# Optimization experiments

Hardware: AMD Instinct MI355X
Metric: run time of the kernel (lower is better)

The kernel has to match this reference:

```python
import math
import jax, jax.numpy as jnp
from jax import lax
import numpy as np

D_MODEL = 1024
BATCH = 2
SEQ = 16384
DEPTH = 2

CTX_LEN = 256
GRID_W = 64
EPS = 1e-6
HEAD_DIM = 64
ATTN_Q_HEADS = 8
ATTN_KV_HEADS = 2
ATTN_GROUP = ATTN_Q_HEADS // ATTN_KV_HEADS
ATTN_Q_DIM = ATTN_Q_HEADS * HEAD_DIM
ATTN_KV_DIM = ATTN_KV_HEADS * HEAD_DIM
WINDOW = 128
BLOCK = 128
ROPE_BASE = 10000.0
GDN_HEADS = 4
GDN_DK = 128
GDN_DV = 128
GDN_QK_DIM = GDN_HEADS * GDN_DK
GDN_V_DIM = GDN_HEADS * GDN_DV
GDN_CONV = 3
CHUNK = 64
HY_SPLITS = (ATTN_Q_DIM, ATTN_KV_DIM, ATTN_KV_DIM, 2 * GDN_QK_DIM + GDN_V_DIM, GDN_V_DIM, 2 * GDN_HEADS, 2 * GDN_HEADS)
HY_IN = sum(HY_SPLITS)
MIX_WIDTH = ATTN_Q_DIM + GDN_V_DIM
SC_CONV = 3
FFN_HIDDEN = -(-8 * D_MODEL // (3 * 256)) * 256


def rms_norm(x, g):
    xf = x.astype(jnp.float32)
    y = xf * lax.rsqrt(jnp.mean(xf * xf, axis=-1, keepdims=True) + EPS)
    return (y * g.astype(jnp.float32)).astype(x.dtype)


def l2_normalize(x):
    return x * lax.rsqrt(jnp.sum(x * x, axis=-1, keepdims=True) + EPS)


def modulate(h, shift, scale):
    return h * (1 + scale) + shift


def ada_params(cond, w, b):
    return jnp.split(jax.nn.silu(cond) @ w + b, 6, axis=-1)


def centred_depthwise_conv(x, w):
    pad = w.shape[0] // 2
    return lax.conv_general_dilated(x, w[:, None, :].astype(x.dtype), window_strides=(1,), padding=[(pad, pad)],
                                    dimension_numbers=('NWC', 'WIO', 'NWC'), feature_group_count=x.shape[-1])


def axial_rope(length):
    rows = length // GRID_W
    row = jnp.broadcast_to(jnp.arange(rows)[:, None], (rows, GRID_W)).reshape(length).astype(jnp.float32)
    col = jnp.broadcast_to(jnp.arange(GRID_W)[None, :], (rows, GRID_W)).reshape(length).astype(jnp.float32)
    n_freq = HEAD_DIM // 4
    inv_freq = ROPE_BASE ** (-jnp.arange(n_freq, dtype=jnp.float32) / n_freq)
    ang = jnp.concatenate([row[:, None] * inv_freq, col[:, None] * inv_freq], axis=-1)
    return jnp.cos(ang), jnp.sin(ang)


def apply_rope(x, cos, sin):
    half = HEAD_DIM // 2
    xf = x.astype(jnp.float32)
    x1, x2 = xf[..., :half], xf[..., half:]
    cs, sn = cos[None, :, None, :], sin[None, :, None, :]
    return jnp.concatenate([x1 * cs - x2 * sn, x2 * cs + x1 * sn], axis=-1).astype(x.dtype)


def windowed_attention(q, k, v, k_ctx, v_ctx, sink_logit):
    B, L = q.shape[:2]
    n_blocks = L // BLOCK
    span = BLOCK + 2 * WINDOW
    scale = HEAD_DIM ** -0.5
    pad = ((0, 0), (WINDOW, WINDOW), (0, 0), (0, 0))
    kp, vp = jnp.pad(k, pad), jnp.pad(v, pad)
    rel = jnp.arange(span)[None, :] - WINDOW - jnp.arange(BLOCK)[:, None]
    in_band = jnp.abs(rel) <= WINDOW
    s_sink = jnp.broadcast_to(sink_logit[None, :, :, None, None], (B, ATTN_KV_HEADS, ATTN_GROUP, BLOCK, 1))

    def one_block(blk):
        start = blk * BLOCK
        qb = lax.dynamic_slice_in_dim(q, start, BLOCK, axis=1)
        kb = lax.dynamic_slice_in_dim(kp, start, span, axis=1)
        vb = lax.dynamic_slice_in_dim(vp, start, span, axis=1)
        key_pos = start - WINDOW + jnp.arange(span)
        valid = in_band & ((key_pos >= 0) & (key_pos < L))[None, :]
        s_loc = jnp.einsum('bnkgd,bmkd->bkgnm', qb, kb).astype(jnp.float32) * scale
        s_loc = jnp.where(valid, s_loc, -jnp.inf)
        s_ctx = jnp.einsum('bnkgd,bckd->bkgnc', qb, k_ctx).astype(jnp.float32) * scale
        p = jax.nn.softmax(jnp.concatenate([s_loc, s_ctx, s_sink], axis=-1), axis=-1).astype(v.dtype)
        return (jnp.einsum('bkgnm,bmkd->bnkgd', p[..., :span], vb)
                + jnp.einsum('bkgnc,bckd->bnkgd', p[..., span:-1], v_ctx))

    out = lax.map(one_block, jnp.arange(n_blocks))
    return jnp.moveaxis(out, 0, 1).reshape(B, L, ATTN_Q_DIM)


def context_attention(q_ctx, k_ctx, v_ctx, sink_logit):
    B, Lc = q_ctx.shape[:2]
    s = jnp.einsum('bnkgd,bckd->bkgnc', q_ctx, k_ctx).astype(jnp.float32) * HEAD_DIM ** -0.5
    s_sink = jnp.broadcast_to(sink_logit[None, :, :, None, None], s.shape[:-1] + (1,))
    p = jax.nn.softmax(jnp.concatenate([s, s_sink], axis=-1), axis=-1).astype(v_ctx.dtype)
    return jnp.einsum('bkgnc,bckd->bnkgd', p[..., :-1], v_ctx).reshape(B, Lc, ATTN_Q_DIM)


def gated_delta_chunked(q, k, v, g, beta, state0):
    B, H, L, dk = q.shape
    dv = v.shape[-1]
    n = L // CHUNK
    q = q.reshape(B, H, n, CHUNK, dk)
    k = k.reshape(B, H, n, CHUNK, dk)
    v = v.reshape(B, H, n, CHUNK, dv)
    g = jnp.cumsum(g.reshape(B, H, n, CHUNK), axis=-1)
    beta = beta.reshape(B, H, n, CHUNK)
    row = jnp.arange(CHUNK)[:, None]
    col = jnp.arange(CHUNK)[None, :]
    decay = jnp.exp(jnp.where(row >= col, g[..., :, None] - g[..., None, :], -jnp.inf))
    k_beta = k * beta[..., None]
    strict = jnp.where(row > col, jnp.einsum('bhncd,bhnsd->bhncs', k_beta, k) * decay, 0.0)
    eye = jnp.broadcast_to(jnp.eye(CHUNK, dtype=q.dtype), strict.shape)
    t_mat = lax.linalg.triangular_solve(eye + strict, eye, left_side=True, lower=True, unit_diagonal=True)
    u = jnp.einsum('bhncs,bhnse->bhnce', t_mat, v * beta[..., None])
    w = jnp.einsum('bhncs,bhnsd->bhncd', t_mat, k_beta * jnp.exp(g)[..., None])
    qk = jnp.einsum('bhncd,bhnsd->bhncs', q, k) * decay
    q_g = q * jnp.exp(g)[..., None]
    g_last = g[..., -1]
    k_tail = k * jnp.exp(g_last[..., None] - g)[..., None]

    def step(S, xs):
        u_c, w_c, qk_c, qg_c, kt_c, gl_c = xs
        v_new = u_c - jnp.einsum('bhcd,bhde->bhce', w_c, S)
        o_c = jnp.einsum('bhcd,bhde->bhce', qg_c, S) + jnp.einsum('bhcs,bhse->bhce', qk_c, v_new)
        S = S * jnp.exp(gl_c)[..., None, None] + jnp.einsum('bhcd,bhce->bhde', kt_c, v_new)
        return S, o_c

    xs = tuple(jnp.moveaxis(t, 2, 0) for t in (u, w, qk, q_g, k_tail, g_last))
    S, o = lax.scan(step, state0, xs)
    return jnp.moveaxis(o, 0, 2).reshape(B, H, L, dv), S


def gdn_prepare(qkv, a_proj, b_proj, conv_w, a_log, dt_bias):
    B, L, _ = qkv.shape
    qkv = jax.nn.silu(centred_depthwise_conv(qkv, conv_w)).astype(jnp.float32)
    q, k, v = jnp.split(qkv, [GDN_QK_DIM, 2 * GDN_QK_DIM], axis=-1)
    q = l2_normalize(q.reshape(B, L, GDN_HEADS, GDN_DK).transpose(0, 2, 1, 3)) * GDN_DK ** -0.5
    k = l2_normalize(k.reshape(B, L, GDN_HEADS, GDN_DK).transpose(0, 2, 1, 3))
    v = v.reshape(B, L, GDN_HEADS, GDN_DV).transpose(0, 2, 1, 3)
    a = a_proj.astype(jnp.float32).reshape(B, L, 2, GDN_HEADS)
    b = b_proj.astype(jnp.float32).reshape(B, L, 2, GDN_HEADS)
    g = -jnp.exp(a_log.astype(jnp.float32)) * jax.nn.softplus(a + dt_bias.astype(jnp.float32))
    beta = jax.nn.sigmoid(b)
    return q, k, v, g.transpose(2, 0, 3, 1), beta.transpose(2, 0, 3, 1)


def bidirectional_gdn(lat, ctx):
    q, k, v, g, beta = lat
    qc, kc, vc, gc, bc = ctx
    zero = jnp.zeros((q.shape[0], GDN_HEADS, GDN_DK, GDN_DV), jnp.float32)
    rev = lambda t: jnp.flip(t, axis=2)
    oc_f, s_f = gated_delta_chunked(qc, kc, vc, gc[0], bc[0], zero)
    o_f, _ = gated_delta_chunked(q, k, v, g[0], beta[0], s_f)
    oc_b, s_b = gated_delta_chunked(rev(qc), rev(kc), rev(vc), rev(gc[1]), rev(bc[1]), zero)
    o_b, _ = gated_delta_chunked(rev(q), rev(k), rev(v), rev(g[1]), rev(beta[1]), s_b)
    return o_f + rev(o_b), oc_f + rev(oc_b)


def gdn_output(o, z, norm_g):
    B, H, L, dv = o.shape
    o = rms_norm(o.transpose(0, 2, 1, 3), norm_g)
    gate = jax.nn.silu(z.astype(jnp.float32)).reshape(B, L, H, dv)
    return (o * gate).reshape(B, L, H * dv).astype(z.dtype)


def split_hybrid(p):
    idx = np.cumsum(HY_SPLITS)[:-1].tolist()
    return jnp.split(p, idx, axis=-1)


def attn_gdn_mixer(h, hc, w_in, w_out, sink, conv_w, a_log, dt_bias, norm_g, ctx_needed):
    B, L, _ = h.shape
    Lc = hc.shape[1]
    q, k, v, qkv, z, a, b = split_hybrid(h @ w_in)
    qc, kc, vc, qkv_c, z_c, a_c, b_c = split_hybrid(hc @ w_in)
    cos, sin = axial_rope(L)
    q = apply_rope(q.reshape(B, L, ATTN_Q_HEADS, HEAD_DIM), cos, sin).reshape(B, L, ATTN_KV_HEADS, ATTN_GROUP, HEAD_DIM)
    k = apply_rope(k.reshape(B, L, ATTN_KV_HEADS, HEAD_DIM), cos, sin)
    v = v.reshape(B, L, ATTN_KV_HEADS, HEAD_DIM)
    kc = kc.reshape(B, Lc, ATTN_KV_HEADS, HEAD_DIM)
    vc = vc.reshape(B, Lc, ATTN_KV_HEADS, HEAD_DIM)
    sink_logit = sink.reshape(ATTN_KV_HEADS, ATTN_GROUP).astype(jnp.float32)
    attn_out = windowed_attention(q, k, v, kc, vc, sink_logit)
    o, oc = bidirectional_gdn(gdn_prepare(qkv, a, b, conv_w, a_log, dt_bias),
                              gdn_prepare(qkv_c, a_c, b_c, conv_w, a_log, dt_bias))
    y = jnp.concatenate([attn_out, gdn_output(o, z, norm_g)], axis=-1) @ w_out
    if not ctx_needed:
        return y, None
    attn_c = context_attention(qc.reshape(B, Lc, ATTN_KV_HEADS, ATTN_GROUP, HEAD_DIM), kc, vc, sink_logit)
    yc = jnp.concatenate([attn_c, gdn_output(oc, z_c, norm_g)], axis=-1) @ w_out
    return y, yc


def short_conv_mixer(h, w_in, conv_w, w_out):
    b_gate, c_gate, u = jnp.split(h @ w_in, 3, axis=-1)
    return (b_gate * centred_depthwise_conv(c_gate * u, conv_w)) @ w_out


def swiglu(h, w_gate, w_up, w_down):
    return (jax.nn.silu(h @ w_gate) * (h @ w_up)) @ w_down


def setup_inputs(seed: int = 0) -> dict:
    key = jax.random.key(seed)
    ks = jax.random.split(key, 24)
    f32 = jnp.float32
    d = D_MODEL
    n_even = (DEPTH + 1) // 2
    n_odd = DEPTH // 2
    normal = lambda k, shape, s: jax.random.normal(k, shape, f32) * s
    gain = lambda k, shape: 1.0 + 0.02 * jax.random.normal(k, shape, f32)
    dt = jnp.exp(jax.random.uniform(ks[15], (n_even, 2, GDN_HEADS), f32, math.log(1e-3), math.log(1e-1)))
    return {
        'x': normal(ks[0], (BATCH, SEQ, d), 1.0),
        'c': normal(ks[1], (BATCH, d), 1.0),
        'ctx': normal(ks[2], (BATCH, CTX_LEN, d), 1.0),
        'c_ctx': normal(ks[3], (d,), 1.0),
        'ada_w': normal(ks[4], (DEPTH, d, 6 * d), 0.5 * d ** -0.5),
        'ada_b': normal(ks[5], (DEPTH, 6 * d), 0.01),
        'pre_mix_g': gain(ks[6], (DEPTH, d)),
        'post_mix_g': gain(ks[7], (DEPTH, d)),
# ... rest of the reference not shown
```

## Files before the change

### kernel.hip

```cpp
#include <hip/hip_runtime.h>
#include <hip/hip_cooperative_groups.h>
#include <cstdio>
#include <cstdint>
namespace cg = cooperative_groups;

__device__ __forceinline__ int tidx() { int t = (int)threadIdx.x; asm volatile("" : "+v"(t)); return t & 511; }
namespace pg8 {
#define PG8_LAS __attribute__((address_space(3)))
typedef unsigned short bf16_t;
typedef short bf16x8 __attribute__((ext_vector_type(8)));
typedef float f32x4 __attribute__((ext_vector_type(4)));
typedef unsigned u32x4 __attribute__((ext_vector_type(4)));
constexpr int BM = 256, BK = 64, HALF = 128, HTB = HALF * BK * 2  , STAGE_BYTES = 8 * HTB, NXCD = 8, WGM = 8;

__host__ __device__ __forceinline__ int lds_byte(int r, int c) { const int st = (r >> 4) * 2 + (c >> 5), rr = r & 15, cc = c & 31, ob = rr * 64 + cc * 2; return st * 1024 + (ob ^ (((ob >> 9) & 1) << 5)); }
__host__ __device__ __forceinline__ void stage_rc(int b, int& R, int& C) { const int st = b / 1024, sb = b % 1024, swz = sb ^ (((sb >> 9) & 1) << 5); R = (st >> 1) * 16 + swz / 64; C = (st & 1) * 32 + (swz % 64) / 2; }
__host__ __device__ __forceinline__ int perm32(int rho) { const int n = rho >> 4, i = rho & 15; return 8 * (i >> 2) + 4 * n + (i & 3); }

struct Unit { int pm, pn; };
struct Gemm { const bf16_t* A; const bf16_t* Bt; int M, N, K; };

struct StaticOrder {
    int nM, nN, nwg, G, c;
    __host__ __device__ void init(int M, int N, int G_, int c_) { nM = M / BM; nN = N / BM; nwg = nM * nN; G = G_; c = c_; }
// ... 417 lines not shown
        for (int part = 0; part < 3; ++part) { const bf16_t* p = P + (size_t)r0 * PG_LD + part * 512 + lane * 8;
            xc[part] = *(const u32x4*)p; xp[part] = t0 > 0 ? *(const u32x4*)(p - PG_LD) : zero4; xn[part] = t0 + 1 < len ? *(const u32x4*)(p + PG_LD) : zero4; }
        for (int i = 0; i < 16; ++i) {
            const int row = r0 + i, t = t0 + i;
#pragma unroll
            for (int part = 0; part < 3; ++part) xnn[part] = (i < 15 && t + 2 < len) ? *(const u32x4*)(P + (size_t)(row + 2) * PG_LD + part * 512 + lane * 8) : zero4;
#pragma unroll
            for (int part = 0; part < 3; ++part) {
                float fc[8], fp[8], fn[8]; unpack8(xc[part], fc); unpack8(xp[part], fp); unpack8(xn[part], fn);
                float y[8]; float ss = 0.f;
#pragma unroll
                for (int e = 0; e < 8; ++e) { const float cv = w0[part][e] * fp[e] + w1[part][e] * fc[e] + w2[part][e] * fn[e]; y[e] = siluf(cv); ss += y[e] * y[e]; }
                if (part < 2) {
                    ss += __shfl_xor(ss, 1); ss += __shfl_xor(ss, 2); ss += __shfl_xor(ss, 4); ss += __shfl_xor(ss, 8);
                    const float r = rsqrtf(ss + EPS) * (part == 0 ? 0.08838834764831845f : 1.f);
#pragma unroll
                    for (int e = 0; e < 8; ++e) y[e] *= r;
                }
                bf16_t* dst = (part == 0 ? QN : part == 1 ? KN : VN) + (size_t)row * 512 + lane * 8;
                *(u32x4*)dst = pack8(y);
            }
#pragma unroll
            for (int part = 0; part < 3; ++part) { xp[part] = xc[part]; xc[part] = xn[part]; xn[part] = xnn[part]; }
        }
    }
}

constexpr int AT_QS = 0, AT_KS = 36864, AT_VT = AT_KS + 320 * 144, AT_VT_STRIDE = 656, AT_ROPE = AT_VT + 64 * 656;
static_assert(AT_ROPE + 32768 <= LDS_BYTES, "attention LDS map");
constexpr int N_ATT_UNITS = 1024;
DI int vt_pos(int i) { return (i & ~31) + ((i >> 2) & 3) * 8 + ((i >> 4) & 1) * 4 + (i & 3); }
DI void attn_load_kv(const Args& a, char* smem, const bf16_t* P, long grow0, int tpos0, int tlen, int nrows, int kvh, bool rope) {
    const int tid = tidx();
    const float2* R = (const float2*)(smem + AT_ROPE);
    u32x4 ka[3], kb[3], vv[5];
#pragma unroll
    for (int it = 0; it < 3; ++it) { const int idx = tid + it * 512, i = idx >> 2, q = idx & 3, t = tpos0 + i; const bool ok = idx < nrows * 4 && t >= 0 && t < tlen;
        ka[it] = (u32x4){0u, 0u, 0u, 0u}; kb[it] = (u32x4){0u, 0u, 0u, 0u};
        if (ok) { const bf16_t* p = P + (grow0 + i) * ATT_LD + 512 + kvh * 64 + q * 8; ka[it] = *(const u32x4*)p; kb[it] = *(const u32x4*)(p + 32); } }
#pragma unroll
    for (int it = 0; it < 5; ++it) { const int idx = tid + it * 512, q = idx / nrows, i = idx - q * nrows, t = tpos0 + i; const bool ok = idx < nrows * 8 && t >= 0 && t < tlen;
        vv[it] = (u32x4){0u, 0u, 0u, 0u};
        if (ok) vv[it] = *(const u32x4*)(P + (grow0 + i) * ATT_LD + 640 + kvh * 64 + q * 8); }
#pragma unroll
    for (int it = 0; it < 3; ++it) { const int idx = tid + it * 512, i = idx >> 2, q = idx & 3, t = tpos0 + i;
        if (idx < nrows * 4) {
            float x1[8], x2[8]; unpack8(ka[it], x1); unpack8(kb[it], x2);
            if (rope && t >= 0 && t < tlen) { const int pp = (q < 2) ? (t >> 6) : (t & 63); const float2* rp = R + pp * 16 + (q & 1) * 8;
#pragma unroll
                for (int e = 0; e < 8; ++e) { const float2 cs = rp[e]; const float o1 = x1[e] * cs.x - x2[e] * cs.y, o2 = x2[e] * cs.x + x1[e] * cs.y; x1[e] = o1; x2[e] = o2; } }
            *(u32x4*)(smem + AT_KS + i * 144 + q * 16) = pack8(x1);
            *(u32x4*)(smem + AT_KS + i * 144 + 64 + q * 16) = pack8(x2); } }
#pragma unroll
    for (int it = 0; it < 5; ++it) { const int idx = tid + it * 512, q = idx / nrows, i = idx - q * nrows;
        if (idx < nrows * 8) { const u32x4 v = vv[it];
            bf16_t* vt = (bf16_t*)(smem + AT_VT) + vt_pos(i); const int d0 = q * 8;
            vt[(d0 + 0) * 328] = (bf16_t)(v.x & 0xffff); vt[(d0 + 1) * 328] = (bf16_t)(v.x >> 16);
            vt[(d0 + 2) * 328] = (bf16_t)(v.y & 0xffff); vt[(d0 + 3) * 328] = (bf16_t)(v.y >> 16);
            vt[(d0 + 4) * 328] = (bf16_t)(v.z & 0xffff); vt[(d0 + 5) * 328] = (bf16_t)(v.z >> 16);
            vt[(d0 + 6) * 328] = (bf16_t)(v.w & 0xffff); vt[(d0 + 7) * 328] = (bf16_t)(v.w >> 16); } }
}
DI void attn_unit(const Args& a, char* smem, int u) {
    const int b = u >> 9, kvh = (u >> 8) & 1, qb = u & 255, q0 = qb * 64;
    const int tid = tidx(), lane = tid & 63, wid = tid >> 6, fr = lane & 15, fq = lane >> 4;
    const bf16_t* P = (const bf16_t*)((const unsigned char*)a.out + OUT_ATT);
    const float2* R = (const float2*)(smem + AT_ROPE);
    bf16_t* MIX = (bf16_t*)(a.ws + OFF_H);
    constexpr float QSCALE = 0.125f * 1.4426950408889634f;
#pragma unroll
    for (int it = 0; it < 2; ++it) { const int idx = tid + it * 512, hr = idx >> 2, q = idx & 3, g = hr >> 6, r = hr & 63; const int t = q0 + r;
      const bf16_t* p = P + ((size_t)b * SEQL + t) * ATT_LD + (kvh * 4 + g) * 64 + q * 8; float x1[8], x2[8];
      unpack8(*(const u32x4*)p, x1); unpack8(*(const u32x4*)(p + 32), x2);
      const int pp = (q < 2) ? (t >> 6) : (t & 63); const float2* rp = R + pp * 16 + (q & 1) * 8;
#pragma unroll
      for (int e = 0; e < 8; ++e) { const float2 cs = rp[e]; const float o1 = (x1[e] * cs.x - x2[e] * cs.y) * QSCALE, o2 = (x2[e] * cs.x + x1[e] * cs.y) * QSCALE; x1[e] = o1; x2[e] = o2; }
      *(u32x4*)(smem + AT_QS + hr * 144 + q * 16) = pack8(x1); *(u32x4*)(smem + AT_QS + hr * 144 + 64 + q * 16) = pack8(x2); }
    const int g = wid >> 1, qs = wid & 1, hq = kvh * 4 + g;
    const int qi0 = q0 + qs * 32 + fr;
    float m_run[2], l_run[2];
    m_run[0] = m_run[1] = a.attn_sink[hq] * 1.4426950408889634f; l_run[0] = l_run[1] = (fq == 0) ? 1.f : 0.f;
    f32x4 O[2][4];
#pragma unroll
    for (int j = 0; j < 2; ++j)
#pragma unroll
        for (int dt = 0; dt < 4; ++dt) O[j][dt] = (f32x4){0.f, 0.f, 0.f, 0.f};
    bf16x8 Qf[2][2];
#pragma unroll
    for (int pass = 0; pass < 2; ++pass) {
        if (pass == 0) attn_load_kv(a, smem, P, (long)b * SEQL + q0 - 128, q0 - 128, SEQL, 320, kvh, true);
        else attn_load_kv(a, smem, P, (long)NLAT + b * CTXL, 0, CTXL, 256, kvh, false);
        __syncthreads();
        if (pass == 0) {
#pragma unroll
            for (int j = 0; j < 2; ++j) { const char* qp = smem + AT_QS + (g * 64 + qs * 32 + j * 16 + fr) * 144 + fq * 16; Qf[j][0] = ldf16(qp); Qf[j][1] = ldf16(qp + 64); } }
        const int ngrp = pass == 0 ? 5 : 4;
#pragma unroll 1
        for (int kk = 0; kk < ngrp; ++kk) {
            f32x4 sc[2][4];
            { const char* kp = smem + AT_KS + (kk * 64 + fr) * 144 + fq * 16;
#pragma unroll
              for (int kt = 0; kt < 4; ++kt) { const bf16x8 k0 = ldf16(kp + kt * 16 * 144), k1 = ldf16(kp + kt * 16 * 144 + 64);
#pragma unroll
                  for (int j = 0; j < 2; ++j) { f32x4 z = {0.f, 0.f, 0.f, 0.f}; z = mfma16(k0, Qf[j][0], z); sc[j][kt] = mfma16(k1, Qf[j][1], z); } } }
            const int kbase = q0 - 128 + kk * 64;
            const bool need_mask = pass == 0 && (kk == 0 || kk == 4 || kbase < 0 || kbase + 64 > SEQL);
            if (need_mask) {
#pragma unroll
                for (int j = 0; j < 2; ++j) { const int qi = qi0 + j * 16;
#pragma unroll
                    for (int kt = 0; kt < 4; ++kt)
#pragma unroll
                        for (int r = 0; r < 4; ++r) { const int k = kbase + kt * 16 + fq * 4 + r; const bool v = k >= 0 && k < SEQL && (qi - k) <= 128 && (k - qi) <= 128; sc[j][kt][r] = v ? sc[j][kt][r] : -1e30f; } }
            }
            bf16x8 Pb[2][2];
#pragma unroll
            for (int j = 0; j < 2; ++j) {
                float mx = m_run[j];
#pragma unroll
                for (int kt = 0; kt < 4; ++kt) mx = fmaxf(fmaxf(mx, fmaxf(sc[j][kt][0], sc[j][kt][1])), fmaxf(sc[j][kt][2], sc[j][kt][3]));
                mx = fmaxf(mx, __shfl_xor(mx, 16)); mx = fmaxf(mx, __shfl_xor(mx, 32));
                const float alpha = __builtin_amdgcn_exp2f(m_run[j] - mx); m_run[j] = mx;
                float ps = 0.f;
#pragma unroll
                for (int kt = 0; kt < 4; ++kt)
#pragma unroll
                    for (int r = 0; r < 4; ++r) { const float pv = __builtin_amdgcn_exp2f(sc[j][kt][r] - mx); sc[j][kt][r] = pv; ps += pv; }
                l_run[j] = l_run[j] * alpha + ps;
                Pb[j][0] = pack2(sc[j][0], sc[j][1]); Pb[j][1] = pack2(sc[j][2], sc[j][3]);
#pragma unroll
                for (int dt = 0; dt < 4; ++dt) O[j][dt] = O[j][dt] * alpha;
            }
            { const char* vp = smem + AT_VT + fr * AT_VT_STRIDE + (kk * 64 + fq * 8) * 2;
#pragma unroll
              for (int dt = 0; dt < 4; ++dt)
#pragma unroll
                  for (int kp = 0; kp < 2; ++kp) { const bf16x8 vf = ldf16(vp + dt * 16 * AT_VT_STRIDE + kp * 64);
                      O[0][dt] = mfma16(vf, Pb[0][kp], O[0][dt]); O[1][dt] = mfma16(vf, Pb[1][kp], O[1][dt]); } }
        }
        __syncthreads();
    }
#pragma unroll
    for (int j = 0; j < 2; ++j) {
        float l = l_run[j]; l += __shfl_xor(l, 16); l += __shfl_xor(l, 32);
        const float inv = 1.f / l;
        bf16_t* op = MIX + ((size_t)b * SEQL + qi0 + j * 16) * DM + hq * 64 + fq * 4;
#pragma unroll
        for (int dt = 0; dt < 4; ++dt) { u32x2 w; w.x = pk2(O[j][dt][0] * inv, O[j][dt][1] * inv); w.y = pk2(O[j][dt][2] * inv, O[j][dt][3] * inv); *(u32x2*)(op + dt * 16) = w; }
    }
}
DI void phase3a(const Args& a, char* smem) { conv_rows(a); }

constexpr int PR_Q = 0, PR_K = 17408, PR_KT = 34816, PR_KB = 53248, PR_VT = 71680, PR_AS = 90112, PR_TS = 107520, PR_TB = 124928, PR_GC = 134144, PR_BETA = 134400;
DI float softplusf(float x) { return fmaxf(x, 0.f) + log1pf(expf(-fabsf(x))); }
struct PrepIn { u32x4 x[2][3], ed[2][3]; float av, bv; };
constexpr int PR_CW = 134656;
DI void prep_load(const Args& a, int r, PrepIn& in) {
    const int dir = r & 1, h = (r >> 1) & 3, cidx = r >> 3, base = cidx * 64;
    const int tid = tidx(), lane = tid & 63;
    const bf16_t* PG = (const bf16_t*)(a.ws + OFF_PG);
    const float* AB = (const float*)(a.ws + OFF_AB);
    int t0, len; if (base < NLAT) { t0 = base & (SEQL - 1); len = SEQL; } else { t0 = (base - NLAT) & (CTXL - 1); len = CTXL; }
    const u32x4 zero4 = {0u, 0u, 0u, 0u};
    const bool lo_side = (lane == 0) != (dir != 0);
    const bool edge = lane == 0 || lane == 63;
    const bool ev = edge && (lo_side ? t0 > 0 : t0 + 64 < len);
    const int etok = lo_side ? base - 1 : base + 64;
#pragma unroll
    for (int it = 0; it < 2; ++it) { const int q = (tid >> 6) + it * 8; const int tok = dir ? base + 63 - lane : base + lane;
#pragma unroll
        for (int part = 0; part < 3; ++part) { const int col = part * 512 + h * 128 + q * 8;
            in.x[it][part] = *(const u32x4*)(PG + (size_t)tok * PG_LD + col);
            in.ed[it][part] = ev ? *(const u32x4*)(PG + (size_t)etok * PG_LD + col) : zero4; } }
    { const int tok = dir ? base + 63 - lane : base + lane; in.av = AB[(size_t)tok * 16 + dir * 4 + h]; in.bv = AB[(size_t)tok * 16 + 8 + dir * 4 + h]; }
}
DI u32x4 shfl4_up(u32x4 v) { u32x4 r; r.x = __shfl_up(v.x, 1); r.y = __shfl_up(v.y, 1); r.z = __shfl_up(v.z, 1); r.w = __shfl_up(v.w, 1); return r; }
DI u32x4 shfl4_dn(u32x4 v) { u32x4 r; r.x = __shfl_down(v.x, 1); r.y = __shfl_down(v.y, 1); r.z = __shfl_down(v.z, 1); r.w = __shfl_down(v.w, 1); return r; }
#define LDS_BARRIER() do { asm volatile("s_waitcnt lgkmcnt(0)" ::: "memory"); __builtin_amdgcn_s_barrier(); asm volatile("" ::: "memory"); } while (0)
DI void prep_unit(const Args& a, char* smem, int r, const PrepIn& in) {
    const int dir = r & 1, h = (r >> 1) & 3, cidx = r >> 3;
    const int tid = tidx(), lane = tid & 63, wid = tid >> 6, fr = lane & 15, fq = lane >> 4;
    float* gc = (float*)(smem + PR_GC); float* beta = (float*)(smem + PR_BETA);
    int slot_;
    { int bb, st; if (cidx < 512) { bb = cidx >> 8; const int n = cidx & 255; st = 4 + (dir ? 255 - n : n); } else { bb = (cidx - 512) >> 2; const int n = (cidx - 512) & 3; st = dir ? 3 - n : n; }
      slot_ = ((bb * 4 + h) * 2 + dir) * 260 + st; }
    const int slot = slot_;
    unsigned char* rec = rec_ptr(a, slot);
    const float* CW = (const float*)(smem + PR_CW); float* SSP = (float*)(smem + PR_AS);
    float yv[2][3][8];
#pragma unroll
    for (int it = 0; it < 2; ++it) { const int idx = tid + it * 512, rr = idx & 63, q = idx >> 6;
#pragma unroll
        for (int part = 0; part < 3; ++part) { float fc[8], fp[8], fn[8];
            const u32x4 xc = in.x[it][part], up = shfl4_up(xc), dn = shfl4_dn(xc), ed = in.ed[it][part];
            const u32x4 fromlo = lane == 0 ? ed : up, fromhi = lane == 63 ? ed : dn;
            unpack8(xc, fc); unpack8(dir ? fromhi : fromlo, fp); unpack8(dir ? fromlo : fromhi, fn);
            const float* cw = CW + part * 512 + h * 128 + q * 8; float ss = 0.f;
#pragma unroll
            for (int e = 0; e < 8; ++e) { const float cv = cw[e] * fp[e] + cw[1536 + e] * fc[e] + cw[3072 + e] * fn[e]; const float y = siluf(cv); yv[it][part][e] = y; ss += y * y; }
            if (part < 2) SSP[(part * 64 + rr) * 16 + q] = ss; } }
    if (wid == 0) {
        const float av = in.av, bv = in.bv;
        float gv = -expf(a.gdn_a_log[dir * 4 + h]) * softplusf(av + a.gdn_dt_bias[dir * 4 + h]);
#pragma unroll
        for (int o = 1; o < 64; o <<= 1) { const float t = __shfl_up(gv, o); if (lane >= o) gv += t; }
        gc[lane] = gv; beta[lane] = 1.f / (1.f + expf(-bv));
        if (lane == 63) ((float*)(a.ws + OFF_EGL))[slot] = expf(gv);
    }
    LDS_BARRIER();
#pragma unroll
    for (int it = 0; it < 2; ++it) {
        const int idx = tid + it * 512, rr = idx & 63, q = idx >> 6;
        float sq = 0.f, sk = 0.f;
#pragma unroll
        for (int j = 0; j < 16; ++j) { sq += SSP[rr * 16 + j]; sk += SSP[(64 + rr) * 16 + j]; }
        const float rq = rsqrtf(sq + EPS) * 0.08838834764831845f, rk = rsqrtf(sk + EPS);
#pragma unroll
        for (int e = 0; e < 8; ++e) { yv[it][0][e] *= rq; yv[it][1][e] *= rk; }
        const u32x4 qv = pack8(yv[it][0]), kv = pack8(yv[it][1]), vv = pack8(yv[it][2]);
        *(u32x4*)(smem + PR_Q + rr * 272 + q * 16) = qv; *(u32x4*)(smem + PR_K + rr * 272 + q * 16) = kv;
        float kf[8], vf[8]; unpack8(kv, kf); unpack8(vv, vf);
        const float bt = beta[rr], be = bt * __expf(gc[rr]);
        bf16_t* kt = (bf16_t*)(smem + PR_KT) + (q * 8) * 72 + rr; bf16_t* kb = (bf16_t*)(smem + PR_KB) + (q * 8) * 72 + rr; bf16_t* vt = (bf16_t*)(smem + PR_VT) + (q * 8) * 72 + rr;
#pragma unroll
        for (int e = 0; e < 8; ++e) { kt[e * 72] = (bf16_t)f2bf(kf[e]); kb[e * 72] = (bf16_t)f2bf(kf[e] * be); vt[e * 72] = (bf16_t)f2bf(vf[e] * bt); }
    }
    LDS_BARRIER();
    float* As = (float*)(smem + PR_AS); float* Ts = (float*)(smem + PR_TS);
#pragma unroll
    for (int tt = 0; tt < 2; ++tt) {
        const int t = wid * 2 + tt, mt = t >> 2, nt = t & 3;
        f32x4 kk = {0.f, 0.f, 0.f, 0.f}, qk = {0.f, 0.f, 0.f, 0.f};
#pragma unroll
        for (int ks = 0; ks < 4; ++ks) {
            const bf16x8 am = ldf16(smem + PR_K + (mt * 16 + fr) * 272 + ks * 64 + fq * 16);
            const bf16x8 bk = ldf16(smem + PR_K + (nt * 16 + fr) * 272 + ks * 64 + fq * 16);
            const bf16x8 bq = ldf16(smem + PR_Q + (nt * 16 + fr) * 272 + ks * 64 + fq * 16);
            kk = mfma16(am, bk, kk); qk = mfma16(am, bq, qk);
        }
        const int i = nt * 16 + fr; const float gi = gc[i], bi = beta[i];
        f32x4 av; u32x2 qw; float qv[4];
#pragma unroll
        for (int j4 = 0; j4 < 4; ++j4) { const int j = mt * 16 + fq * 4 + j4; const float dg = gi - gc[j];
            const float edg = __expf(dg); av[j4] = (i > j) ? bi * kk[j4] * edg : 0.f; qv[j4] = (i >= j) ? qk[j4] * edg : 0.f; }
        *(f32x4*)(As + i * 68 + mt * 16 + fq * 4) = av;
        qw.x = pk2(qv[0], qv[1]); qw.y = pk2(qv[2], qv[3]);
        *(u32x2*)(rec + REC_QK + (i * 64 + (mt >> 1) * 32 + fq * 8 + (mt & 1) * 4) * 2) = qw;
    }
    LDS_BARRIER();
    if (wid == 0) {
        const int bI = lane >> 4, c = lane & 15; float x[16];
#pragma unroll
        for (int i = 0; i < 16; ++i) { float sacc = (i == c) ? 1.f : 0.f; const float* ar = As + (bI * 16 + i) * 68 + bI * 16;
#pragma unroll
            for (int j = 0; j < i; ++j) sacc -= ar[j] * x[j];
            x[i] = sacc; }
#pragma unroll
        for (int i = 0; i < 16; ++i) Ts[(bI * 16 + i) * 68 + bI * 16 + c] = x[i];
    }
    LDS_BARRIER();
    { float* scr = (float*)(smem + PR_TB) + wid * 16 * 17;
#pragma unroll
      for (int bI = 1; bI < 4; ++bI) {
          if (wid < bI) { const int bJ = wid; f32x4 racc = {0.f, 0.f, 0.f, 0.f};
              for (int bK = bJ; bK < bI; ++bK) {
#pragma unroll
                  for (int kk = 0; kk < 4; ++kk) { const float av = As[(bI * 16 + fr) * 68 + bK * 16 + kk * 4 + fq], bv = Ts[(bK * 16 + kk * 4 + fq) * 68 + bJ * 16 + fr];
                      racc = __builtin_amdgcn_mfma_f32_16x16x4f32(av, bv, racc, 0, 0, 0); } }
#pragma unroll
              for (int j = 0; j < 4; ++j) scr[(fq * 4 + j) * 17 + fr] = racc[j];
              asm volatile("s_waitcnt lgkmcnt(0)" ::: "memory"); __builtin_amdgcn_wave_barrier();
              f32x4 tacc = {0.f, 0.f, 0.f, 0.f};
#pragma unroll
              for (int kk = 0; kk < 4; ++kk) { const float av = Ts[(bI * 16 + fr) * 68 + bI * 16 + kk * 4 + fq], bv = scr[(kk * 4 + fq) * 17 + fr];
                  tacc = __builtin_amdgcn_mfma_f32_16x16x4f32(av, bv, tacc, 0, 0, 0); }
#pragma unroll
              for (int j = 0; j < 4; ++j) Ts[(bI * 16 + fq * 4 + j) * 68 + bJ * 16 + fr] = -tacc[j];
          }
          LDS_BARRIER();
      } }
    for (int idx = tid; idx < 2048; idx += 512) { const int i = idx >> 5, j2 = (idx & 31) * 2; const bool up = (j2 >> 4) > (i >> 4);
        *(unsigned*)(smem + PR_TB + i * 144 + j2 * 2) = up ? 0u : pk2(Ts[i * 68 + j2], Ts[i * 68 + j2 + 1]); }
    LDS_BARRIER();
#pragma unroll
    for (int tt = 0; tt < 4; ++tt) {
        const int t = wid * 4 + tt;
        { const int ct = t & 3, et = t >> 2; f32x4 acc = {0.f, 0.f, 0.f, 0.f};
#pragma unroll
          for (int ks = 0; ks < 2; ++ks) acc = mfma16(ldf16(smem + PR_TB + (ct * 16 + fr) * 144 + ks * 64 + fq * 16), ldf16(smem + PR_VT + (et * 16 + fr) * 144 + ks * 64 + fq * 16), acc);
          u32x2 w; w.x = pk2(acc[0], acc[1]); w.y = pk2(acc[2], acc[3]);
          *(u32x2*)(rec + REC_UT + ((et * 16 + fr) * 64 + ct * 16 + fq * 4) * 2) = w; }
        { const int ct = t & 3, dt = t >> 2; f32x4 acc = {0.f, 0.f, 0.f, 0.f};
#pragma unroll
          for (int ks = 0; ks < 2; ++ks) acc = mfma16(ldf16(smem + PR_KB + (dt * 16 + fr) * 144 + ks * 64 + fq * 16), ldf16(smem + PR_TB + (ct * 16 + fr) * 144 + ks * 64 + fq * 16), acc);
          u32x2 w; w.x = pk2(acc[0], acc[1]); w.y = pk2(acc[2], acc[3]);
          *(u32x2*)(rec + REC_W + ((ct * 16 + fr) * 128 + (dt >> 1) * 32 + fq * 8 + (dt & 1) * 4) * 2) = w; }
    }
    const float glast = gc[63];
    for (int idx = tid; idx < 1024; idx += 512) {
        { const int rr = idx >> 4, q = idx & 15; float f[8]; unpack8(*(const u32x4*)(smem + PR_Q + rr * 272 + q * 16), f); const float e = __expf(gc[rr]);
#pragma unroll
          for (int j = 0; j < 8; ++j) f[j] *= e;
          const int p0 = (q >> 2) * 32 + ((q >> 1) & 1) * 4; u32x2 w0, w1; w0.x = pk2(f[0], f[1]); w0.y = pk2(f[2], f[3]); w1.x = pk2(f[4], f[5]); w1.y = pk2(f[6], f[7]);
          *(u32x2*)(rec + REC_QG + (rr * 128 + p0 + ((2 * q) & 3) * 8) * 2) = w0; *(u32x2*)(rec + REC_QG + (rr * 128 + p0 + ((2 * q + 1) & 3) * 8) * 2) = w1; }
        { const int d = idx >> 3, q = idx & 7; float f[8]; unpack8(*(const u32x4*)(smem + PR_KT + d * 144 + q * 16), f);
#pragma unroll
          for (int j = 0; j < 8; ++j) f[j] *= __expf(glast - gc[q * 8 + j]);
          const int p0 = (q >> 2) * 32 + ((q >> 1) & 1) * 4; u32x2 w0, w1; w0.x = pk2(f[0], f[1]); w0.y = pk2(f[2], f[3]); w1.x = pk2(f[4], f[5]); w1.y = pk2(f[6], f[7]);
          *(u32x2*)(rec + REC_KTT + (d * 64 + p0 + ((2 * q) & 3) * 8) * 2) = w0; *(u32x2*)(rec + REC_KTT + (d * 64 + p0 + ((2 * q + 1) & 3) * 8) * 2) = w1; }
    }
    LDS_BARRIER();
}
DI void phase3b(const Args& a, char* smem) {
    const int G = (int)gridDim.x; int r = (int)blockIdx.x;
    { float* CWs = (float*)(smem + PR_CW); for (int i = tidx(); i < 4608; i += 512) CWs[i] = a.gdn_conv_w[i]; }
    __syncthreads();
    PrepIn cur, nxt;
    if (r < NREC) prep_load(a, r, cur);
    for (; r < NREC; r += G) {
        if (r + G < NREC) prep_load(a, r + G, nxt);
        prep_unit(a, smem, r, cur);
        cur = nxt;
    }
}

constexpr int SC_W = 0, SC_QG = 18432, SC_KTT = 36864, SC_QK = 57344, SC_UT = 67584, SC_EGL = 70144, SC_BUF = 70160, SC_NP = 3712, SC_OST = 2 * 70160;
DI int scan_rec(int b, int h, int dir, int step) { return ((b * 4 + h) * 2 + dir) * 260 + step; }
#define SC_BARRIER() do { asm volatile("s_waitcnt lgkmcnt(0)" ::: "memory"); __builtin_amdgcn_s_barrier(); asm volatile("" ::: "memory"); } while (0)
DI void scan_unit(const Args& a, char* smem, int u) {
    const int sl = u & 7, chain = u >> 3, dir = chain & 1, h = (chain >> 1) & 3, b = chain >> 3, e0 = sl * 16;
    const int tid = tidx(), lane = tid & 63, wid = __builtin_amdgcn_readfirstlane(tid >> 6), fr = lane & 15, fq = lane >> 4;
    const float* EGL = (const float*)(a.ws + OFF_EGL);
    bf16_t* Ob = (bf16_t*)(a.ws + OFF_O) + (size_t)dir * NLAT * 512;
    constexpr int NSTEP = 260;
    if (wid == 0) {
        f32x4 S[8];
#pragma unroll
        for (int i = 0; i < 8; ++i) S[i] = (f32x4){0.f, 0.f, 0.f, 0.f};
        for (int step = -1; step <= NSTEP; ++step) {
            if (step >= 0 && step < NSTEP) {
                const char* buf = smem + (step & 1) * SC_BUF;
                const float egl = *(const float*)(buf + SC_EGL);
                if (sl == 0 && lane == 0) __hip_atomic_store((unsigned*)(a.ws + OFF_PROG) + chain * 16, (unsigned)step, __ATOMIC_RELAXED, __HIP_MEMORY_SCOPE_AGENT);
                const char* pw = buf + SC_W + fr * 288 + fq * 16; const char* pq = buf + SC_QG + fr * 288 + fq * 16;
                const char* pk = buf + SC_QK + fr * 160 + fq * 16; const char* pt = buf + SC_KTT + fr * 160 + fq * 16;
                bf16x8 fa[8], fb[8];
#define LD_WQ(F, ct) do { _Pragma("unroll") for (int kk = 0; kk < 4; ++kk) { F[kk] = ldf16(pw + (ct) * 16 * 288 + kk * 64); F[4 + kk] = ldf16(pq + (ct) * 16 * 288 + kk * 64); } } while (0)
#define LD_QK(F) do { _Pragma("unroll") for (int ct = 0; ct < 4; ++ct) { F[2 * ct] = ldf16(pk + ct * 16 * 160); F[2 * ct + 1] = ldf16(pk + ct * 16 * 160 + 64); } } while (0)
#define LD_KT(F, d0) do { _Pragma("unroll") for (int dd = 0; dd < 4; ++dd) { F[2 * dd] = ldf16(pt + ((d0) + dd) * 16 * 160); F[2 * dd + 1] = ldf16(pt + ((d0) + dd) * 16 * 160 + 64); } } while (0)
#define MM_WQ(F, ct) do { f32x4 acc = {0.f, 0.f, 0.f, 0.f}, accq = {0.f, 0.f, 0.f, 0.f}; \
        _Pragma("unroll") for (int kk = 0; kk < 4; ++kk) { acc = mfma16(F[kk], Sb[kk], acc); accq = mfma16(F[4 + kk], Sb[kk], accq); } \
        vn[ct][0] = bflo(uu[ct].x) - acc[0]; vn[ct][1] = bfhi(uu[ct].x) - acc[1]; vn[ct][2] = bflo(uu[ct].y) - acc[2]; vn[ct][3] = bfhi(uu[ct].y) - acc[3]; oo[ct] = accq; } while (0)
                LD_WQ(fa, 0);
                u32x2 uu[4];
#pragma unroll
                for (int ct = 0; ct < 4; ++ct) uu[ct] = *(const u32x2*)(buf + SC_UT + fr * 160 + (ct * 16 + fq * 4) * 2);
                bf16x8 Sb[4];
#pragma unroll
                for (int kk = 0; kk < 4; ++kk) Sb[kk] = pack2(S[2 * kk], S[2 * kk + 1]);
                f32x4 vn[4], oo[4];
                LD_WQ(fb, 1); __builtin_amdgcn_sched_barrier(0);
                MM_WQ(fa, 0); __builtin_amdgcn_sched_barrier(0);
                LD_WQ(fa, 2); __builtin_amdgcn_sched_barrier(0);
                MM_WQ(fb, 1); __builtin_amdgcn_sched_barrier(0);
                LD_WQ(fb, 3); __builtin_amdgcn_sched_barrier(0);
                MM_WQ(fa, 2); __builtin_amdgcn_sched_barrier(0);
                LD_QK(fa); __builtin_amdgcn_sched_barrier(0);
                MM_WQ(fb, 3); __builtin_amdgcn_sched_barrier(0);
                LD_KT(fb, 0); __builtin_amdgcn_sched_barrier(0);
                bf16x8 Vb[2]; Vb[0] = pack2(vn[0], vn[1]); Vb[1] = pack2(vn[2], vn[3]);
#pragma unroll
                for (int ct = 0; ct < 4; ++ct) { oo[ct] = mfma16(fa[2 * ct], Vb[0], oo[ct]); oo[ct] = mfma16(fa[2 * ct + 1], Vb[1], oo[ct]); }
                __builtin_amdgcn_sched_barrier(0);
                LD_KT(fa, 4); __builtin_amdgcn_sched_barrier(0);
#pragma unroll
                for (int dd = 0; dd < 4; ++dd) { S[dd] = S[dd] * egl; S[dd] = mfma16(fb[2 * dd], Vb[0], S[dd]); S[dd] = mfma16(fb[2 * dd + 1], Vb[1], S[dd]); }
                __builtin_amdgcn_sched_barrier(0);
#pragma unroll
                for (int dd = 0; dd < 4; ++dd) { S[4 + dd] = S[4 + dd] * egl; S[4 + dd] = mfma16(fa[2 * dd], Vb[0], S[4 + dd]); S[4 + dd] = mfma16(fa[2 * dd + 1], Vb[1], S[4 + dd]); }
#undef LD_WQ
#undef LD_QK
#undef LD_KT
#undef MM_WQ
                if (step >= 4) { bf16_t* ost = (bf16_t*)(smem + SC_OST + (step & 1) * 2048);
#pragma unroll
                    for (int ct = 0; ct < 4; ++ct) { const unsigned w0 = pk2(oo[ct][0], oo[ct][1]), w1 = pk2(oo[ct][2], oo[ct][3]); const int c0 = ct * 16 + fq * 4;
                        ost[(c0 + 0) * 16 + fr] = (bf16_t)(w0 & 0xffff); ost[(c0 + 1) * 16 + fr] = (bf16_t)(w0 >> 16); ost[(c0 + 2) * 16 + fr] = (bf16_t)(w1 & 0xffff); ost[(c0 + 3) * 16 + fr] = (bf16_t)(w1 >> 16); }
                }
            }
            SC_BARRIER();
        }
    } else {
        u32x4 tA[9], tB[9], tC[9]; float eA = 0.f, eB = 0.f, eC = 0.f;
#define SC_LOAD(T, E, st) do { const int rn_ = scan_rec(b, h, dir, (st)); const unsigned char* rec_ = rec_ptr(a, rn_); \
        _Pragma("unroll") for (int it = 0; it < 9; ++it) { const int p = tid - 64 + it * 448; \
            if (p < SC_NP) { const unsigned char* src = p < 3584 ? rec_ + p * 16 : rec_ + REC_UT + e0 * 128 + (p - 3584) * 16; T[it] = *(const u32x4*)src; } } \
        if (tid == 64) E = EGL[rn_]; } while (0)
#define SC_WRITE(T, E, st) do { char* buf_ = smem + ((st) & 1) * SC_BUF; if (tid == 64) *(float*)(buf_ + SC_EGL) = E; \
        _Pragma("unroll") for (int it = 0; it < 9; ++it) { const int p = tid - 64 + it * 448; \
            if (p < SC_NP) { int off; \
                if (p < 2048) off = (p >> 10) * 18432 + ((p & 1023) >> 4) * 288 + (p & 15) * 16; \
                else if (p < 3584) { const int q = p - 2048; off = SC_KTT + (q >> 3) * 160 + (q & 7) * 16; } \
                else { const int q = p - 3584; off = SC_UT + (q >> 3) * 160 + (q & 7) * 16; } \
                *(u32x4*)(buf_ + off) = T[it]; } } } while (0)
#define SC_ITER(T, E, st) do { if ((st) <= NSTEP) { \
        if ((st) + 1 < NSTEP) SC_WRITE(T, E, (st) + 1); \
        if ((st) - 1 >= 4 && (st) - 1 < NSTEP && tid < 192) { const int ps = (st) - 1, n = ps - 4, chunk = dir ? 255 - n : n; const int q = tid - 64, c = q >> 1, hf = q & 1; \
            const size_t tok = (size_t)b * SEQL + chunk * 64 + (dir ? 63 - c : c); \
            *(u32x4*)(Ob + tok * 512 + h * 128 + e0 + hf * 8) = *(const u32x4*)(smem + SC_OST + (ps & 1) * 2048 + c * 32 + hf * 16); } \
        if ((st) + 4 < NSTEP) SC_LOAD(T, E, (st) + 4); \
        SC_BARRIER(); } } while (0)
        SC_LOAD(tA, eA, 0); SC_LOAD(tB, eB, 1); SC_LOAD(tC, eC, 2);
        for (int st = -1; st <= NSTEP; st += 3) { SC_ITER(tA, eA, st); SC_ITER(tB, eB, st + 1); SC_ITER(tC, eC, st + 2); }
#undef SC_ITER
#undef SC_WRITE
#undef SC_LOAD
    }
}
constexpr int SC_LEAD = 12;
DI void scan_prefetch(const Args& a, int chain, int phase_, int nph) {
    const int tid = tidx(); unsigned acc = 0u;
    unsigned* prog = (unsigned*)(a.ws + OFF_PROG) + chain * 16; int budget = 8192;
    for (int step = phase_; step < 260; step += nph) {
        while (budget > 0 && (int)__hip_atomic_load(prog, __ATOMIC_RELAXED, __HIP_MEMORY_SCOPE_AGENT) + SC_LEAD < step) { __builtin_amdgcn_s_sleep(8); --budget; }
        const unsigned char* rec = rec_ptr(a, chain * 260 + step);
        u32x4 v[9];
#pragma unroll
        for (int it = 0; it < 9; ++it) v[it] = *(const u32x4*)(rec + (size_t)(tid + it * 512) * 16);
#pragma unroll
        for (int it = 0; it < 9; ++it) acc ^= v[it].x ^ v[it].y ^ v[it].z ^ v[it].w;
    }
    if (acc == 0x9e3779b9u) ((unsigned*)(a.ws))[tid] = acc;
}
DI void phase4(const Args& a, char* smem) {
    const int G = (int)gridDim.x, NS = G >= 256 ? 128 : (G >= 2 ? G / 2 : 0), NPF = G >= 256 ? 32 : 0;
    if (NS == 0) { for (int u = 0; u < 128; ++u) scan_unit(a, smem, u);
        { const u32x4* src = (const u32x4*)(a.ws + OFF_ROPE); u32x4* dst = (u32x4*)(smem + AT_ROPE); for (int i = tidx(); i < 2048; i += 512) dst[i] = src[i]; } __syncthreads();
        for (int u = 0; u < N_ATT_UNITS; ++u) attn_unit(a, smem, u);
        __syncthreads(); for (int g = P0_WT_EARLY; g < P0_WT_GROUPS; ++g) p0_wt_group(a, smem, g); return; }
    if ((int)blockIdx.x < NS) {
        if (NS == 128) { const int blk = (int)blockIdx.x, xcd = blk & 7, j = blk >> 3; scan_unit(a, smem, ((xcd * 2 + (j >> 3)) << 3) | (j & 7)); }
        else for (int u = blockIdx.x; u < 128; u += NS) scan_unit(a, smem, u); }
    else if ((int)blockIdx.x < NS + NPF) { const int p = (int)blockIdx.x - NS, xcd = p & 7, j = p >> 3;
        scan_prefetch(a, xcd * 2 + (j & 1), j >> 1, 2); }
    else { const int NA = G - NS - NPF, ab = (int)blockIdx.x - NS - NPF;
        { const u32x4* src = (const u32x4*)(a.ws + OFF_ROPE); u32x4* dst = (u32x4*)(smem + AT_ROPE); for (int i = tidx(); i < 2048; i += 512) dst[i] = src[i]; }
        __syncthreads();
        for (int u = ab; u < N_ATT_UNITS; u += NA) attn_unit(a, smem, u);
        __syncthreads(); for (int g = P0_WT_EARLY + ab; g < P0_WT_GROUPS; g += NA) p0_wt_group(a, smem, g); }
}

DI void phase5(const Args& a) {
    const int lane = tidx() & 63, wid = tidx() >> 6;
    const bf16_t* Of = (const bf16_t*)(a.ws + OFF_O); const bf16_t* Obk = Of + (size_t)NLAT * 512; const bf16_t* Z = (const bf16_t*)(a.ws + OFF_Z);
    bf16_t* MIX = (bf16_t*)(a.ws + OFF_H);
    float ng[8];
#pragma unroll
    for (int e = 0; e < 8; ++e) ng[e] = a.gdn_norm_g[(lane & 15) * 8 + e];
    const int rs = (int)gridDim.x * 8;
    u32x4 nf, nb, nz;
    { const int row0 = blockIdx.x * 8 + wid; if (row0 < NLAT) { nf = *(const u32x4*)(Of + (size_t)row0 * 512 + lane * 8); nb = *(const u32x4*)(Obk + (size_t)row0 * 512 + lane * 8); nz = *(const u32x4*)(Z + (size_t)row0 * 512 + lane * 8); } }
    for (int row = blockIdx.x * 8 + wid; row < NLAT; row += rs) {
        float of[8], ob[8], z[8];
        unpack8(nf, of); unpack8(nb, ob); unpack8(nz, z);
        { const int nrow = row + rs; if (nrow < NLAT) { nf = *(const u32x4*)(Of + (size_t)nrow * 512 + lane * 8); nb = *(const u32x4*)(Obk + (size_t)nrow * 512 + lane * 8); nz = *(const u32x4*)(Z + (size_t)nrow * 512 + lane * 8); } }
        float ss = 0.f;
#pragma unroll
        for (int e = 0; e < 8; ++e) { of[e] += ob[e]; ss += of[e] * of[e]; }
        ss += __shfl_xor(ss, 1); ss += __shfl_xor(ss, 2); ss += __shfl_xor(ss, 4); ss += __shfl_xor(ss, 8);
        const float r = rsqrtf(ss * (1.f / 128.f) + EPS);
#pragma unroll
        for (int e = 0; e < 8; ++e) of[e] = of[e] * r * ng[e] * siluf(z[e]);
        *(u32x4*)(MIX + (size_t)row * DM + 512 + lane * 8) = pack8(of);
    }
}
// ... 144 lines not shown
```

Before: 2.775 ms.

## Share GDN prep conv and normalisation across both scan directions per chunk

The GDN prep phase used to process each (chunk, head, direction) record on its own, reloading the same token tile and recomputing the depthwise conv, SiLU and L2 normalisation for the forward and backward directions. It now handles a (chunk, head) pair: the tile is loaded and the conv/normalisation computed once in natural token order, then a loop over both directions mirrors the row index for the reverse direction and writes each direction's record. Work distribution changes so full pairs go to blocks first and leftover pairs are split by direction for balance. This roughly halves global loads and conv work in the prep phase, at the cost of holding more packed values in registers across the direction loop and adding extra barriers.

```diff
diff --git a/kernel.hip b/kernel.hip
--- a/kernel.hip
+++ b/kernel.hip
@@ -593,54 +593,68 @@
 
 constexpr int PR_Q = 0, PR_K = 17408, PR_KT = 34816, PR_KB = 53248, PR_VT = 71680, PR_AS = 90112, PR_TS = 107520, PR_TB = 124928, PR_GC = 134144, PR_BETA = 134400;
 DI float softplusf(float x) { return fmaxf(x, 0.f) + log1pf(expf(-fabsf(x))); }
-struct PrepIn { u32x4 x[2][3], ed[2][3]; float av, bv; };
+struct PrepIn { u32x4 x[2][3], ed[2][3]; float av[2], bv[2]; };
 constexpr int PR_CW = 134656;
-DI void prep_load(const Args& a, int r, PrepIn& in) {
-    const int dir = r & 1, h = (r >> 1) & 3, cidx = r >> 3, base = cidx * 64;
+DI void prep_load(const Args& a, int p, PrepIn& in) {
+    const int h = p & 3, cidx = p >> 2, base = cidx * 64;
     const int tid = tidx(), lane = tid & 63;
     const bf16_t* PG = (const bf16_t*)(a.ws + OFF_PG);
     const float* AB = (const float*)(a.ws + OFF_AB);
     int t0, len; if (base < NLAT) { t0 = base & (SEQL - 1); len = SEQL; } else { t0 = (base - NLAT) & (CTXL - 1); len = CTXL; }
     const u32x4 zero4 = {0u, 0u, 0u, 0u};
-    const bool lo_side = (lane == 0) != (dir != 0);
-    const bool edge = lane == 0 || lane == 63;
-    const bool ev = edge && (lo_side ? t0 > 0 : t0 + 64 < len);
-    const int etok = lo_side ? base - 1 : base + 64;
-#pragma unroll
-    for (int it = 0; it < 2; ++it) { const int q = (tid >> 6) + it * 8; const int tok = dir ? base + 63 - lane : base + lane;
+    const bool ev = (lane == 0 && t0 > 0) || (lane == 63 && t0 + 64 < len);
+    const int etok = lane == 0 ? base - 1 : base + 64;
+#pragma unroll
+    for (int it = 0; it < 2; ++it) { const int q = (tid >> 6) + it * 8; const int tok = base + lane;
 #pragma unroll
         for (int part = 0; part < 3; ++part) { const int col = part * 512 + h * 128 + q * 8;
             in.x[it][part] = *(const u32x4*)(PG + (size_t)tok * PG_LD + col);
             in.ed[it][part] = ev ? *(const u32x4*)(PG + (size_t)etok * PG_LD + col) : zero4; } }
-    { const int tok = dir ? base + 63 - lane : base + lane; in.av = AB[(size_t)tok * 16 + dir * 4 + h]; in.bv = AB[(size_t)tok * 16 + 8 + dir * 4 + h]; }
+#pragma unroll
+    for (int d = 0; d < 2; ++d) { const int tok = d ? base + 63 - lane : base + lane; in.av[d] = AB[(size_t)tok * 16 + d * 4 + h]; in.bv[d] = AB[(size_t)tok * 16 + 8 + d * 4 + h]; }
 }
 DI u32x4 shfl4_up(u32x4 v) { u32x4 r; r.x = __shfl_up(v.x, 1); r.y = __shfl_up(v.y, 1); r.z = __shfl_up(v.z, 1); r.w = __shfl_up(v.w, 1); return r; }
 DI u32x4 shfl4_dn(u32x4 v) { u32x4 r; r.x = __shfl_down(v.x, 1); r.y = __shfl_down(v.y, 1); r.z = __shfl_down(v.z, 1); r.w = __shfl_down(v.w, 1); return r; }
 #define LDS_BARRIER() do { asm volatile("s_waitcnt lgkmcnt(0)" ::: "memory"); __builtin_amdgcn_s_barrier(); asm volatile("" ::: "memory"); } while (0)
-DI void prep_unit(const Args& a, char* smem, int r, const PrepIn& in) {
-    const int dir = r & 1, h = (r >> 1) & 3, cidx = r >> 3;
+DI void prep_pair(const Args& a, char* smem, int p, int dmask, const PrepIn& in) {
+    const int h = p & 3, cidx = p >> 2;
     const int tid = tidx(), lane = tid & 63, wid = tid >> 6, fr = lane & 15, fq = lane >> 4;
     float* gc = (float*)(smem + PR_GC); float* beta = (float*)(smem + PR_BETA);
+    const float* CW = (const float*)(smem + PR_CW); float* SSP = (float*)(smem + PR_AS);
+    u32x4 qvv[2], kvv[2], vvv[2];
+    { float yv[2][3][8];
+#pragma unroll
+      for (int it = 0; it < 2; ++it) { const int idx = tid + it * 512, rr = idx & 63, q = idx >> 6;
+#pragma unroll
+        for (int part = 0; part < 3; ++part) { float fc[8], fp[8], fn[8];
+            const u32x4 xc = in.x[it][part], up = shfl4_up(xc), dn = shfl4_dn(xc), ed = in.ed[it][part];
+            unpack8(xc, fc); unpack8(lane == 0 ? ed : up, fp); unpack8(lane == 63 ? ed : dn, fn);
+            const float* cw = CW + part * 512 + h * 128 + q * 8; float ss = 0.f;
+#pragma unroll
+            for (int e = 0; e < 8; ++e) { const float cv = cw[e] * fp[e] + cw[1536 + e] * fc[e] + cw[3072 + e] * fn[e]; const float y = siluf(cv); yv[it][part][e] = y; ss += y * y; }
+            if (part < 2) SSP[(part * 64 + rr) * 16 + q] = ss; } }
+      LDS_BARRIER();
+#pragma unroll
+      for (int it = 0; it < 2; ++it) { const int rr = lane;
+        float sq = 0.f, sk = 0.f;
+#pragma unroll
+        for (int j = 0; j < 16; ++j) { sq += SSP[rr * 16 + j]; sk += SSP[(64 + rr) * 16 + j]; }
+        const float rq = rsqrtf(sq + EPS) * 0.08838834764831845f, rk = rsqrtf(sk + EPS);
+#pragma unroll
+        for (int e = 0; e < 8; ++e) { yv[it][0][e] *= rq; yv[it][1][e] *= rk; }
+        qvv[it] = pack8(yv[it][0]); kvv[it] = pack8(yv[it][1]); vvv[it] = pack8(yv[it][2]); }
+      LDS_BARRIER();
+    }
+#pragma unroll 1
+  for (int dir = 0; dir < 2; ++dir) {
+    if (!((dmask >> dir) & 1)) continue;
     int slot_;
     { int bb, st; if (cidx < 512) { bb = cidx >> 8; const int n = cidx & 255; st = 4 + (dir ? 255 - n : n); } else { bb = (cidx - 512) >> 2; const int n = (cidx - 512) & 3; st = dir ? 3 - n : n; }
       slot_ = ((bb * 4 + h) * 2 + dir) * 260 + st; }
     const int slot = slot_;
     unsigned char* rec = rec_ptr(a, slot);
-    const float* CW = (const float*)(smem + PR_CW); float* SSP = (float*)(smem + PR_AS);
-    float yv[2][3][8];
-#pragma unroll
-    for (int it = 0; it < 2; ++it) { const int idx = tid + it * 512, rr = idx & 63, q = idx >> 6;
-#pragma unroll
-        for (int part = 0; part < 3; ++part) { float fc[8], fp[8], fn[8];
-            const u32x4 xc = in.x[it][part], up = shfl4_up(xc), dn = shfl4_dn(xc), ed = in.ed[it][part];
-            const u32x4 fromlo = lane == 0 ? ed : up, fromhi = lane == 63 ? ed : dn;
-            unpack8(xc, fc); unpack8(dir ? fromhi : fromlo, fp); unpack8(dir ? fromlo : fromhi, fn);
-            const float* cw = CW + part * 512 + h * 128 + q * 8; float ss = 0.f;
-#pragma unroll
-            for (int e = 0; e < 8; ++e) { const float cv = cw[e] * fp[e] + cw[1536 + e] * fc[e] + cw[3072 + e] * fn[e]; const float y = siluf(cv); yv[it][part][e] = y; ss += y * y; }
-            if (part < 2) SSP[(part * 64 + rr) * 16 + q] = ss; } }
     if (wid == 0) {
-        const float av = in.av, bv = in.bv;
+        const float av = dir ? in.av[1] : in.av[0], bv = dir ? in.bv[1] : in.bv[0];
         float gv = -expf(a.gdn_a_log[dir * 4 + h]) * softplusf(av + a.gdn_dt_bias[dir * 4 + h]);
 #pragma unroll
         for (int o = 1; o < 64; o <<= 1) { const float t = __shfl_up(gv, o); if (lane >= o) gv += t; }
@@ -650,14 +664,8 @@
     LDS_BARRIER();
 #pragma unroll
     for (int it = 0; it < 2; ++it) {
-        const int idx = tid + it * 512, rr = idx & 63, q = idx >> 6;
-        float sq = 0.f, sk = 0.f;
-#pragma unroll
-        for (int j = 0; j < 16; ++j) { sq += SSP[rr * 16 + j]; sk += SSP[(64 + rr) * 16 + j]; }
-        const float rq = rsqrtf(sq + EPS) * 0.08838834764831845f, rk = rsqrtf(sk + EPS);
-#pragma unroll
-        for (int e = 0; e < 8; ++e) { yv[it][0][e] *= rq; yv[it][1][e] *= rk; }
-        const u32x4 qv = pack8(yv[it][0]), kv = pack8(yv[it][1]), vv = pack8(yv[it][2]);
+        const int idx = tid + it * 512, q = idx >> 6, rr = dir ? 63 - lane : lane;
+        const u32x4 qv = qvv[it], kv = kvv[it], vv = vvv[it];
         *(u32x4*)(smem + PR_Q + rr * 272 + q * 16) = qv; *(u32x4*)(smem + PR_K + rr * 272 + q * 16) = kv;
         float kf[8], vf[8]; unpack8(kv, kf); unpack8(vv, vf);
         const float bt = beta[rr], be = bt * __expf(gc[rr]);
@@ -750,17 +758,27 @@
           *(u32x2*)(rec + REC_KTT + (d * 64 + p0 + ((2 * q) & 3) * 8) * 2) = w0; *(u32x2*)(rec + REC_KTT + (d * 64 + p0 + ((2 * q + 1) & 3) * 8) * 2) = w1; }
     }
     LDS_BARRIER();
+  }
+}
+DI bool prep_item(int i, int G, int b, int& p, int& dmask) {
+    constexpr int NPAIR = NREC / 2; const int nmain = NPAIR / G;
+    if (i < nmain) { p = i * G + b; dmask = 3; return true; }
+    const int u = (i - nmain) * G + b, left = NPAIR - nmain * G;
+    if (u < 2 * left) { p = nmain * G + (u >> 1); dmask = 1 << (u & 1); return true; }
+    return false;
 }
 DI void phase3b(const Args& a, char* smem) {
-    const int G = (int)gridDim.x; int r = (int)blockIdx.x;
+    const int G = (int)gridDim.x, b = (int)blockIdx.x;
     { float* CWs = (float*)(smem + PR_CW); for (int i = tidx(); i < 4608; i += 512) CWs[i] = a.gdn_conv_w[i]; }
     __syncthreads();
-    PrepIn cur, nxt;
-    if (r < NREC) prep_load(a, r, cur);
-    for (; r < NREC; r += G) {
-        if (r + G < NREC) prep_load(a, r + G, nxt);
-        prep_unit(a, smem, r, cur);
-        cur = nxt;
+    PrepIn cur, nxt; int p, dm, pn, dmn;
+    bool have = prep_item(0, G, b, p, dm);
+    if (have) prep_load(a, p, cur);
+    for (int i = 0; have; ++i) {
+        const bool hn = prep_item(i + 1, G, b, pn, dmn);
+        if (hn) prep_load(a, pn, nxt);
+        prep_pair(a, smem, p, dm, cur);
+        cur = nxt; p = pn; dm = dmn; have = hn;
     }
 }
 
```

Result: faster. 2.718 ms (-2.1%).
